# Optimization experiments

Measured on AMD Instinct MI355X. Metric: run time of the kernel, lower is better.

The kernel has to match this reference:

```python
"""Two-layer interleaved hybrid decoder trunk.

Layer 0 token mixer: Griffin recurrent block (width-4 causal depthwise conv + RG-LRU, GeLU gate branch).
Layer 1 token mixer: forgetting attention (FoX) with per-head data-dependent forget gates and QK-norm.
Every layer: macaron pair of half-step SwiGLU FFNs around the mixing sub-layer, and 4-head cross-attention
into a fixed set of memory tokens as a parallel head group of the mixing sub-layer (one combined input
projection, concatenation of head groups, one output projection).

Inputs:  x (BATCH, SEQ, D_MODEL) float32, mem (BATCH, 256, D_MODEL) float32, plus parameters.
Output:  (BATCH, SEQ, D_MODEL).
"""
import jax, jax.numpy as jnp
from jax import lax

D_MODEL = 1024
BATCH = 8
SEQ = 4096
DEPTH = 2

N_MEM = 256
HEAD_DIM = 64
MIX_HEADS = 12
MIX_WIDTH = MIX_HEADS * HEAD_DIM
MEM_HEADS = 4
MEM_WIDTH = MEM_HEADS * HEAD_DIM
CAT_WIDTH = MIX_WIDTH + MEM_WIDTH
D_FF = 2816
CONV_WIDTH = 4
LRU_C = 8.0
BLOCK_Q = 128
NORM_EPS = 1e-6
F32 = jnp.float32


def rmsnorm(x, g):
    xf = x.astype(F32)
    y = xf * lax.rsqrt(jnp.mean(xf * xf, axis=-1, keepdims=True) + NORM_EPS)
    return (y * g.astype(F32)).astype(x.dtype)


def swiglu(x, w_in, w_out):
    gate, up = jnp.split(x @ w_in, 2, axis=-1)
    return (jax.nn.silu(gate) * up) @ w_out


def memory_keys_values(mem, norm_g, w_kv, k_norm_g):
    B, N, _ = mem.shape
    k, v = jnp.split(rmsnorm(mem, norm_g) @ w_kv, 2, axis=-1)
    k = rmsnorm(k.reshape(B, N, MEM_HEADS, HEAD_DIM), k_norm_g)
    v = v.reshape(B, N, MEM_HEADS, HEAD_DIM)
    return k, v


def memory_cross_attention(q, mk, mv):
    B, S = q.shape[:2]
    s = jnp.einsum('bshd,bnhd->bhsn', q, mk, preferred_element_type=F32) * (HEAD_DIM ** -0.5)
    p = jax.nn.softmax(s, axis=-1)
    o = jnp.einsum('bhsn,bnhd->bshd', p.astype(mv.dtype), mv)
    return o.reshape(B, S, MEM_WIDTH)


def causal_depthwise_conv(u, w, b):
    S = u.shape[1]
    up = jnp.pad(u, ((0, 0), (CONV_WIDTH - 1, 0), (0, 0)))
    y = b
    for tap in range(CONV_WIDTH):
        y = y + up[:, tap:tap + S] * w[tap]
    return y


def _linear_recurrence_combine(c1, c2):
    a1, b1 = c1
    a2, b2 = c2
    return a1 * a2, a2 * b1 + b2


def rg_lru(xc, w_rg, b_rg, w_ig, b_ig, lam):
    B, S, W = xc.shape
    xh = xc.reshape(B, S, MIX_HEADS, HEAD_DIM)
    r = jax.nn.sigmoid(jnp.einsum('bshi,hij->bshj', xh, w_rg).reshape(B, S, W) + b_rg).astype(F32)
    gi = jax.nn.sigmoid(jnp.einsum('bshi,hij->bshj', xh, w_ig).reshape(B, S, W) + b_ig).astype(F32)
    log_a = -LRU_C * r * jax.nn.softplus(-lam.astype(F32))
    a = jnp.exp(log_a)
    bx = jnp.sqrt(-jnp.expm1(2.0 * log_a)) * (gi * xc.astype(F32))
    _, hs = lax.associative_scan(_linear_recurrence_combine, (a, bx), axis=1)
    return hs.astype(xc.dtype)


def forgetting_attention(q, k, v, f_logit, b_f, q_g, k_g):
    B, S, _ = q.shape
    q = rmsnorm(q.reshape(B, S, MIX_HEADS, HEAD_DIM), q_g).transpose(0, 2, 1, 3)
    k = rmsnorm(k.reshape(B, S, MIX_HEADS, HEAD_DIM), k_g).transpose(0, 2, 1, 3)
    v = v.reshape(B, S, MIX_HEADS, HEAD_DIM).transpose(0, 2, 1, 3)
    log_f = jax.nn.log_sigmoid(f_logit.astype(F32) + b_f.astype(F32))
    cum = jnp.cumsum(log_f, axis=1).transpose(0, 2, 1)
    nb = S // BLOCK_Q
    q_blocks = q.reshape(B, MIX_HEADS, nb, BLOCK_Q, HEAD_DIM).transpose(2, 0, 1, 3, 4)
    c_blocks = cum.reshape(B, MIX_HEADS, nb, BLOCK_Q).transpose(2, 0, 1, 3)
    key_pos = jnp.arange(S)
    scale = HEAD_DIM ** -0.5

    def one_block(args):
        qb, cb, bi = args
        s = jnp.einsum('bhqd,bhkd->bhqk', qb, k, preferred_element_type=F32) * scale
        s = s + cb[..., None] - cum[:, :, None, :]
        q_pos = bi * BLOCK_Q + jnp.arange(BLOCK_Q)
        s = jnp.where(key_pos[None, :] <= q_pos[:, None], s, -jnp.inf)
        p = jax.nn.softmax(s, axis=-1)
        return jnp.einsum('bhqk,bhkd->bhqd', p.astype(v.dtype), v)

    o = lax.map(one_block, (q_blocks, c_blocks, jnp.arange(nb)))
    return o.transpose(1, 0, 3, 2, 4).reshape(B, S, MIX_WIDTH)


def setup_inputs(seed: int = 0) -> dict:
    key = jax.random.key(seed)
    ks = iter(jax.random.split(key, 40))
    n_lru = (DEPTH + 1) // 2
    n_fox = DEPTH // 2

    def nrm(shape, fan_in):
        return jax.random.normal(next(ks), shape, F32) * (fan_in ** -0.5)

    def gain(shape):
        return 1.0 + 0.1 * jax.random.normal(next(ks), shape, F32)

    def small(shape, s=0.1):
        return s * jax.random.normal(next(ks), shape, F32)

    x = jax.random.normal(next(ks), (BATCH, SEQ, D_MODEL), F32)
    mem = jax.random.normal(next(ks), (BATCH, N_MEM, D_MODEL), F32)
    u = jax.random.uniform(next(ks), (n_lru, MIX_WIDTH), F32, minval=0.9, maxval=0.999)
    a0 = u ** (1.0 / LRU_C)
    lru_lambda = jnp.log(a0) - jnp.log1p(-a0)
    return {
        "x": x,
        "mem": mem,
        "mem_norm_g": gain((D_MODEL,)),
        "mem_w_kv": nrm((D_MODEL, 2 * MEM_WIDTH), D_MODEL),
        "mem_k_norm_g": gain((HEAD_DIM,)),
        "ffn1_norm_g": gain((DEPTH, D_MODEL)),
        "ffn1_w_in": nrm((DEPTH, D_MODEL, 2 * D_FF), D_MODEL),
        "ffn1_w_out": nrm((DEPTH, D_FF, D_MODEL), D_FF),
        "mix_norm_g": gain((DEPTH, D_MODEL)),
        "mix_w_out": nrm((DEPTH, CAT_WIDTH, D_MODEL), CAT_WIDTH),
        "memq_norm_g": gain((DEPTH, HEAD_DIM)),
        "ffn2_norm_g": gain((DEPTH, D_MODEL)),
        "ffn2_w_in": nrm((DEPTH, D_MODEL, 2 * D_FF), D_MODEL),
        "ffn2_w_out": nrm((DEPTH, D_FF, D_MODEL), D_FF),
        "lru_w_in": nrm((n_lru, D_MODEL, 2 * MIX_WIDTH + MEM_WIDTH), D_MODEL),
        "lru_conv_w": nrm((n_lru, CONV_WIDTH, MIX_WIDTH), CONV_WIDTH),
        "lru_conv_b": small((n_lru, MIX_WIDTH), 0.01),
        "lru_w_rg": nrm((n_lru, MIX_HEADS, HEAD_DIM, HEAD_DIM), HEAD_DIM),
        "lru_b_rg": small((n_lru, MIX_WIDTH)),
        "lru_w_ig": nrm((n_lru, MIX_HEADS, HEAD_DIM, HEAD_DIM), HEAD_DIM),
        "lru_b_ig": small((n_lru, MIX_WIDTH)),
        "lru_lambda": lru_lambda,
        "fox_w_in": nrm((n_fox, D_MODEL, 3 * MIX_WIDTH + MIX_HEADS + MEM_WIDTH), D_MODEL),
        "fox_b_f": jax.random.uniform(next(ks), (n_fox, MIX_HEADS), F32, minval=1.0, maxval=6.0),
        "fox_q_norm_g": gain((n_fox, HEAD_DIM)),
        "fox_k_norm_g": gain((n_fox, HEAD_DIM)),
    }


def reference(x, mem, mem_norm_g, mem_w_kv, mem_k_norm_g,
              ffn1_norm_g, ffn1_w_in, ffn1_w_out,
              mix_norm_g, mix_w_out, memq_norm_g,
              ffn2_norm_g, ffn2_w_in, ffn2_w_out,
              lru_w_in, lru_conv_w, lru_conv_b, lru_w_rg, lru_b_rg, lru_w_ig, lru_b_ig, lru_lambda,
              fox_w_in, fox_b_f, fox_q_norm_g, fox_k_norm_g):
    B, S, _ = x.shape
    mem_k, mem_v = memory_keys_values(mem, mem_norm_g, mem_w_kv, mem_k_norm_g)
    h = x
    for i in range(DEPTH):
        j = i // 2
        h = h + 0.5 * swiglu(rmsnorm(h, ffn1_norm_g[i]), ffn1_w_in[i], ffn1_w_out[i])
        hn = rmsnorm(h, mix_norm_g[i])
        if i % 2 == 0:
            x_br, g_br, q_mem = jnp.split(hn @ lru_w_in[j], [MIX_WIDTH, 2 * MIX_WIDTH], axis=-1)
            xc = causal_depthwise_conv(x_br, lru_conv_w[j], lru_conv_b[j])
            tok = rg_lru(xc, lru_w_rg[j], lru_b_rg[j], lru_w_ig[j], lru_b_ig[j], lru_lambda[j])
            tok = tok * jax.nn.gelu(g_br)
        else:
            q, k, v, f_logit, q_mem = jnp.split(
                hn @ fox_w_in[j],
                [MIX_WIDTH, 2 * MIX_WIDTH, 3 * MIX_WIDTH, 3 * MIX_WIDTH + MIX_HEADS], axis=-1)
            tok = forgetting_attention(q, k, v, f_logit, fox_b_f[j], fox_q_norm_g[j], fox_k_norm_g[j])
        q_mem = rmsnorm(q_mem.reshape(B, S, MEM_HEADS, HEAD_DIM), memq_norm_g[i])
        cross = memory_cross_attention(q_mem, mem_k, mem_v)
        h = h + jnp.concatenate([tok, cross], axis=-1) @ mix_w_out[i]
        h = h + 0.5 * swiglu(rmsnorm(h, ffn2_norm_g[i]), ffn2_w_in[i], ffn2_w_out[i])
    return h
```

## Files before the change

### kernel.hip

```cpp
#include <hip/hip_runtime.h>
#include <cstdio>
#include <cstdint>
namespace pg8 {
#define PG8_LAS __attribute__((address_space(3)))
typedef unsigned short bf16_t;
typedef short bf16x8 __attribute__((ext_vector_type(8)));
typedef float f32x4 __attribute__((ext_vector_type(4)));
typedef unsigned u32x4 __attribute__((ext_vector_type(4)));
constexpr int BM = 256, BK = 64, HALF = 128, HTB = HALF * BK * 2  , STAGE_BYTES = 8 * HTB, NXCD = 8, WGM = 8;

__host__ __device__ __forceinline__ int lds_byte(int r, int c) { const int st = (r >> 4) * 2 + (c >> 5), rr = r & 15, cc = c & 31, ob = rr * 64 + cc * 2; return st * 1024 + (ob ^ (((ob >> 9) & 1) << 5)); }
__host__ __device__ __forceinline__ void stage_rc(int b, int& R, int& C) { const int st = b / 1024, sb = b % 1024, swz = sb ^ (((sb >> 9) & 1) << 5); R = (st >> 1) * 16 + swz / 64; C = (st & 1) * 32 + (swz % 64) / 2; }
__host__ __device__ __forceinline__ int perm32(int rho) { const int n = rho >> 4, i = rho & 15; return 8 * (i >> 2) + 4 * n + (i & 3); }

struct Unit { int pm, pn; };
struct Gemm { const bf16_t* A; const bf16_t* Bt; int M, N, K; };

struct StaticOrder {
    int nM, nN, nwg, G, c;
    __host__ __device__ void init(int M, int N, int G_, int c_) { nM = M / BM; nN = N / BM; nwg = nM * nN; G = G_; c = c_; }
    __host__ __device__ bool next(int i, Unit& u) const {
        const long L = (long)i * G + c; if (L >= nwg) return false;
        int wgid = (int)L; { const int q = nwg / NXCD, r = nwg % NXCD, xcd = wgid % NXCD, off = wgid / NXCD; wgid = (xcd < r ? xcd * (q + 1) : r * (q + 1) + (xcd - r) * q) + off; }
        const int nig = WGM * nN, gid = wgid / nig, fm = gid * WGM, gsz = (nM - fm) < WGM ? (nM - fm) : WGM;
// ... 453 lines not shown
  #undef GAPA
  #undef GAPB
  #undef EX
  #undef VRD
  #undef KRD
  #undef STEP
  #undef ENDW
  {auto rr=__builtin_amdgcn_permlane32_swap(__float_as_uint(l_reg),__float_as_uint(l_reg),false,false);l_reg=__uint_as_float(rr[0])+__uint_as_float(rr[1]);}
  if(hi==0)wsf[32+r32]=l_reg;asm volatile("s_waitcnt lgkmcnt(0)":::"memory");
  float rli[16];
  #pragma unroll
  for(int r=0;r<16;++r)rli[r]=__builtin_amdgcn_rcpf(wsf[32+crow(r,hi)]);
  bf16*Ow=Ow0+(long)(wid*QBLK)*opitch;
  { bf16*stg=(bf16*)(shm+LDS_OST)+wid*2048;
    #pragma unroll
    for(int r=0;r<16;++r){const int orow=crow(r,hi);
      #pragma unroll
      for(int d0=0;d0<2;++d0)stg[orow*64+d0*32+r32]=__float2bfloat16(o[d0][r]*rli[r]);}
    asm volatile("s_waitcnt lgkmcnt(0)":::"memory");
    #pragma unroll
    for(int i=0;i<4;++i){const int row=i*8+(lane>>3),ch=lane&7; const u32x4 v=*(const u32x4*)(stg+row*64+ch*8); ATTN_STORE16(Ow+(long)row*opitch+ch*8,v);} }
  asm volatile("s_waitcnt lgkmcnt(0)\n\ts_barrier":::"memory");
  #undef CINIT
  #undef CINITH
  #undef DMA_K
  #undef DMA_V
  #undef CMASK
  #undef START
  #undef RESC
  #undef ROT
}
constexpr int ATTN_LDS_BYTES=LDS_BYTES;
#undef SBAR
#undef WAIT_BAR
}
#include <hip/hip_cooperative_groups.h>
namespace cg = cooperative_groups;

#define GAS __attribute__((address_space(1)))
#define LAS __attribute__((address_space(3)))
typedef unsigned short bf16;
typedef unsigned v4u __attribute__((ext_vector_type(4)));
typedef unsigned v2u __attribute__((ext_vector_type(2)));
typedef float f32x4 __attribute__((ext_vector_type(4)));
typedef float f32x16 __attribute__((ext_vector_type(16)));
typedef short bf16x8 __attribute__((ext_vector_type(8)));

constexpr int NWAVES = 8;
constexpr int BATCH = 8, SEQ = 4096, DM = 1024, M = BATCH * SEQ;
constexpr int NMEM = 256, MROWS = BATCH * NMEM;
constexpr int MIXW = 768, MEMW = 256, DFF = 2816, NH = 12, HD = 64;
constexpr int N_LRU = 2 * MIXW + MEMW;
constexpr int N_FOX_SRC = 3 * MIXW + NH + MEMW;
constexpr int N_FOX_GEMM = 2560;
constexpr int N_FOX = 2816;
constexpr float C2 = 0.125f * 1.4426950408889634f;
constexpr float LOG2E = 1.4426950408889634f;

constexpr size_t MiB = 1u << 20;
constexpr size_t WS_WRG = 1 * MiB, WS_WIG = 1 * MiB + 128 * 1024;
constexpr size_t WS_WKV = 2 * MiB, WS_WOUT0 = 3 * MiB, WS_WOUT1 = 5 * MiB, WS_WLRU = 7 * MiB, WS_WFOX = 11 * MiB;
constexpr size_t WS_W1 = 17 * MiB, W1_BYTES = 11 * MiB;
constexpr size_t WS_W2 = 61 * MiB, W2_BYTES = 5 * MiB + 512 * 1024;
constexpr size_t WS_MEMB = 83 * MiB, WS_MEMKV = 87 * MiB;
constexpr size_t WS_SSQ = 89 * MiB, WS_SSQM = 91 * MiB;
constexpr size_t WS_LOGF = 92 * MiB, WS_CK = 94 * MiB, WS_SUMM = 96 * MiB;
constexpr size_t WS_HB = 98 * MiB, WS_CAT = 162 * MiB, WS_R = 226 * MiB, WS_END = 402 * MiB;
constexpr size_t R_AL = (size_t)M * N_LRU * 2;
static_assert(R_AL + (size_t)M * MIXW * 2 <= 176 * MiB, "R region");

constexpr int RING_BYTES = 131072, LDS_BYTES = 147456, XS_OFF = RING_BYTES, MISC_OFF = RING_BYTES + 8192;
static_assert(attn_body::ATTN_LDS_BYTES <= RING_BYTES, "attention LDS");

__device__ __forceinline__ unsigned f2bf(float f) { unsigned u = __builtin_bit_cast(unsigned, f); return (u + 0x7fffu + ((u >> 16) & 1u)) >> 16; }
__device__ __forceinline__ unsigned pk2(float lo, float hi) { return f2bf(lo) | (f2bf(hi) << 16); }
__device__ __forceinline__ float bf_lo(unsigned w) { return __builtin_bit_cast(float, w << 16); }
__device__ __forceinline__ float bf_hi(unsigned w) { return __builtin_bit_cast(float, w & 0xffff0000u); }
__device__ __forceinline__ float wave_sum(float v) {
#pragma unroll
    for (int o = 1; o < 64; o <<= 1) v += __shfl_xor(v, o);
    return v;
}

typedef GAS unsigned gu32;
#define RLX_AGENT __ATOMIC_RELAXED, __HIP_MEMORY_SCOPE_AGENT
#define XB_TMO      128
#define XB_XCNT(j)  (256  + 64 * (j))
#define XB_XSUB(j)  (1280 + 64 * (j))
#define XB_XGEN(j)  (2304 + 64 * (j))
#define XB_TOP      3328
#define XB_TOPGEN   3392
#define XCD_BAR_WORDS 3456
#define XB_SPIN_CAP (1u << 18)

__device__ __forceinline__ unsigned xb_ld(unsigned* p)              { return __hip_atomic_load(p, __ATOMIC_RELAXED, __HIP_MEMORY_SCOPE_AGENT); }
__device__ __forceinline__ unsigned xb_add(unsigned* p, unsigned v) { return __hip_atomic_fetch_add(p, v, __ATOMIC_RELAXED, __HIP_MEMORY_SCOPE_AGENT); }
__device__ __forceinline__ unsigned xb_xcc_id() { return (unsigned)__builtin_amdgcn_s_getreg((3 << 11) | 20) & 0xFu; }
#define XB_SPIN(cond, bar) do { unsigned _sp = 0; while (cond) { __builtin_amdgcn_s_sleep(1); \
    if ((++_sp & 255u) == 0u) { if (xb_ld(&(bar)[XB_TMO])) break; if (_sp > XB_SPIN_CAP) { atomicAdd(&(bar)[XB_TMO], 1u); break; } } } } while (0)

struct XcdBarrier {
    unsigned* bar; unsigned x;
    volatile LAS unsigned* st;
};

__device__ __forceinline__ XcdBarrier xcd_barrier_post(unsigned* bar, volatile LAS unsigned* st) {
    XcdBarrier b; b.bar = bar; b.x = xb_xcc_id(); b.st = st;
    if (threadIdx.x == 0) (void)xb_add(&bar[XB_XCNT(b.x)], 1u);
    return b;
}
__device__ __forceinline__ void xcd_barrier_complete(unsigned* bar, unsigned x, unsigned& nloc, unsigned& nx) {
    const unsigned G = gridDim.x * gridDim.y * gridDim.z;
    unsigned sum, cnt, mine, sp = 0u;
    for (;;) {
        sum = 0u; cnt = 0u; mine = 0u;
#pragma unroll
        for (unsigned j = 0; j < 16; ++j) { const unsigned c = xb_ld(&bar[XB_XCNT(j)]); sum += c; cnt += (c > 0u) ? 1u : 0u; mine = (j == x) ? c : mine; }
        if (sum == G) break;
        __builtin_amdgcn_s_sleep(1);
        if ((++sp & 255u) == 0u) { if (xb_ld(&bar[XB_TMO])) break; if (sp > XB_SPIN_CAP) { atomicAdd(&bar[XB_TMO], 1u); break; } }
    }
    nloc = mine > 0u ? mine : 1u; nx = cnt > 0u ? cnt : 1u;
}

__device__ __forceinline__ void xcd_barrier(const XcdBarrier& b) {
    asm volatile("s_waitcnt vmcnt(0)" ::: "memory");
    __syncthreads();
    if (threadIdx.x == 0) {
        unsigned* bar = b.bar;
        __builtin_amdgcn_s_waitcnt(0);
        unsigned nloc = b.st[0], nx = b.st[1];
        if (nloc == 0u) { xcd_barrier_complete(bar, b.x, nloc, nx); b.st[0] = nloc; b.st[1] = nx; }
        const unsigned old = xb_add(&bar[XB_XSUB(b.x)], 1u);
        const unsigned gen = old / nloc;
        if (old + 1u == (gen + 1u) * nloc) {
            __builtin_amdgcn_fence(__ATOMIC_RELEASE, "agent");
            asm volatile("s_waitcnt vmcnt(0)" ::: "memory");
            const unsigned og = xb_add(&bar[XB_TOP], 1u);
            const unsigned tg = og / nx;
            if (og + 1u == (tg + 1u) * nx) xb_add(&bar[XB_TOPGEN], 1u);
            else XB_SPIN(xb_ld(&bar[XB_TOPGEN]) == tg, bar);
            __builtin_amdgcn_fence(__ATOMIC_ACQUIRE, "agent");
            xb_add(&bar[XB_XGEN(b.x)], 1u);
            asm volatile("s_waitcnt vmcnt(0)" ::: "memory");
        } else {
            XB_SPIN(xb_ld(&bar[XB_XGEN(b.x)]) == gen, bar);
            __builtin_amdgcn_fence(__ATOMIC_ACQUIRE, "agent");
            asm volatile("s_waitcnt vmcnt(0)" ::: "memory");
        }
    }
    __syncthreads();
}

__device__ __forceinline__ void item_load(const float* W, int Nsrc, const float* g, int src0, int nvalid, int k0, int lane, float (&v)[32]) {
    const int n = lane & 31, kh = lane >> 5; const bool ok = n < nvalid; const float* wp = W + (size_t)(k0 + kh) * Nsrc + src0 + n;
#pragma unroll
    for (int i = 0; i < 32; ++i) v[i] = ok ? wp[(size_t)(2 * i) * Nsrc] : 0.f;
    if (g) {
#pragma unroll
        for (int i = 0; i < 32; ++i) v[i] *= g[k0 + 2 * i + kh]; }
}
__device__ __forceinline__ void item_store(const float (&v)[32], bf16* Bt, int K, int n0, int k0, LAS float* scr, int lane) {
    { const int n = lane & 31, kh = lane >> 5;
#pragma unroll
      for (int i = 0; i < 32; ++i) scr[(2 * i + kh) * 33 + n] = v[i]; }
    asm volatile("s_waitcnt lgkmcnt(0)" ::: "memory");
    const int c = lane & 7;
#pragma unroll
    for (int j = 0; j < 4; ++j) { const int n = (lane >> 3) + 8 * j; const LAS float* s = scr + (8 * c) * 33 + n;
        v4u o; o.x = pk2(s[0 * 33], s[1 * 33]); o.y = pk2(s[2 * 33], s[3 * 33]); o.z = pk2(s[4 * 33], s[5 * 33]); o.w = pk2(s[6 * 33], s[7 * 33]);
        *(v4u*)(Bt + (size_t)(n0 + n) * K + k0 + 8 * c) = o; }
    asm volatile("s_waitcnt lgkmcnt(0)" ::: "memory");
}
__device__ __forceinline__ void granule_map(int mode, int gr, int& src0, int& nvalid) {
    const int n0 = gr * 32; nvalid = 32;
    if (mode == 0) { src0 = n0; return; }
    const int tile = n0 >> 8, L = n0 & 255;
    if (mode == 1) { src0 = (L < 128) ? (128 * tile + L) : (DFF + 128 * tile + (L - 128)); return; }
    const int a = 64 * ((L >> 5) & 3) + 32 * (L >> 7);
    const int lc = 256 * tile + a;
    if (mode == 2) { src0 = lc; return; }
    if (lc < 3 * MIXW) { src0 = lc; return; }
    if (lc < 3 * MIXW + MEMW) { src0 = lc + NH; return; }
    if (lc == 3 * MIXW + MEMW) { src0 = 3 * MIXW; nvalid = NH; return; }
    src0 = 0; nvalid = 0;
}
__device__ __forceinline__ void convert_weight(const float* W, int K, int Nsrc, int Ndst, const float* g, bf16* Bt, int mode, LAS float* scr, int lane, int gw, int NGW) {
    const int nk = K / 64, ngr = Ndst / 32, items = nk * ngr;
    for (int it = gw; it < items; it += 2 * NGW) {
        const int it2 = it + NGW; const bool two = it2 < items;
        const int gr = it % ngr, kb = it / ngr, gr2 = two ? it2 % ngr : gr, kb2 = two ? it2 / ngr : kb;
        int src0, nvalid, src02, nvalid2; granule_map(mode, gr, src0, nvalid); granule_map(mode, gr2, src02, nvalid2);
        float va[32], vb[32];
        item_load(W, Nsrc, g, src0, nvalid, kb * 64, lane, va);
        if (two) item_load(W, Nsrc, g, src02, nvalid2, kb2 * 64, lane, vb);
        item_store(va, Bt, K, gr * 32, kb * 64, scr, lane);
        if (two) item_store(vb, Bt, K, gr2 * 32, kb2 * 64, scr, lane);
    }
}
__device__ __forceinline__ void row_to_bf16_ssq(const float* xrow, bf16* orow, float* ssqrow, int lane) {
    const f32x4* xr = (const f32x4*)xrow + lane; f32x4 v[4]; float s = 0.f;
#pragma unroll
    for (int j = 0; j < 4; ++j) { v[j] = xr[64 * j]; s += (v[j][0] * v[j][0] + v[j][1] * v[j][1]) + (v[j][2] * v[j][2] + v[j][3] * v[j][3]); }
    s = wave_sum(s);
    v2u* o8 = (v2u*)orow + lane;
#pragma unroll
    for (int j = 0; j < 4; ++j) { v2u w; w.x = pk2(v[j][0], v[j][1]); w.y = pk2(v[j][2], v[j][3]); o8[64 * j] = w; }
    if (lane < 4) ssqrow[lane] = (lane == 0) ? s : 0.f;
}

__device__ __forceinline__ void rows4_to_bf16_ssq(const float* x, bf16* o, float* ssq, int m0, int stride, int lane) {
    f32x4 v[4][4];
#pragma unroll
    for (int r = 0; r < 4; ++r)
#pragma unroll
        for (int j = 0; j < 4; ++j) v[r][j] = ((const f32x4*)(x + (size_t)(m0 + r * stride) * DM) + lane)[64 * j];
#pragma unroll
    for (int r = 0; r < 4; ++r) { const int m = m0 + r * stride; float s = 0.f;
#pragma unroll
        for (int j = 0; j < 4; ++j) s += (v[r][j][0] * v[r][j][0] + v[r][j][1] * v[r][j][1]) + (v[r][j][2] * v[r][j][2] + v[r][j][3] * v[r][j][3]);
        s = wave_sum(s);
        v2u* o8 = (v2u*)(o + (size_t)m * DM) + lane;
#pragma unroll
        for (int j = 0; j < 4; ++j) { v2u w; w.x = pk2(v[r][j][0], v[r][j][1]); w.y = pk2(v[r][j][2], v[r][j][3]); o8[64 * j] = w; }
        if (lane < 4) ssq[(size_t)m * 4 + lane] = (lane == 0) ? s : 0.f; }
}

namespace lru {
constexpr int XCS = 68;
constexpr int XC_BYTES = 32 * XCS * 4;
constexpr int OFF_WS = NWAVES * XC_BYTES;
constexpr int OFF_CARRY = OFF_WS + NWAVES * 64 * 2 * 4;
__device__ __forceinline__ int crow(int r, int hi) { return (r & 3) + 8 * (r >> 2) + 4 * hi; }
__device__ __forceinline__ float sigm(float x) { return __builtin_amdgcn_rcpf(1.0f + __builtin_amdgcn_exp2f(-x * LOG2E)); }

__device__ __forceinline__ void unit_a(int b, int h, int c, const bf16* P, const float* conv_w, const float* conv_b, const bf16* WrgT, const bf16* WigT,
                                       const float* b_rg, const float* b_ig, const float* lam, bf16* cat, bf16* AL, float* summ, LAS unsigned char* lds) {
    int tid_ = threadIdx.x; asm volatile("" : "+v"(tid_)); const int tid = tid_, lane = tid & 63, r32 = lane & 31, hi = lane >> 5; const int w = __builtin_amdgcn_readfirstlane(tid >> 6);
    const int t0 = c * 256 + w * 32; const long row0 = (long)b * SEQ + t0;
    LAS float* xc = (LAS float*)(lds + w * XC_BYTES);
    bf16x8 afr[4];
#pragma unroll
    for (int kk = 0; kk < 4; ++kk) {
        const int ch0 = 16 * kk + 8 * hi, gch = h * HD + ch0;
        f32x4 a0 = *(const f32x4*)(conv_b + gch), a1 = *(const f32x4*)(conv_b + gch + 4);
#pragma unroll
        for (int tap = 0; tap < 4; ++tap) {
            const int tt = t0 + r32 - 3 + tap;
            if (tt >= 0) {
                const v4u xv = *(const v4u*)(P + (size_t)(row0 + r32 - 3 + tap) * N_LRU + gch);
                const f32x4 w0 = *(const f32x4*)(conv_w + tap * MIXW + gch), w1 = *(const f32x4*)(conv_w + tap * MIXW + gch + 4);
                a0[0] += w0[0] * bf_lo(xv.x); a0[1] += w0[1] * bf_hi(xv.x); a0[2] += w0[2] * bf_lo(xv.y); a0[3] += w0[3] * bf_hi(xv.y);
                a1[0] += w1[0] * bf_lo(xv.z); a1[1] += w1[1] * bf_hi(xv.z); a1[2] += w1[2] * bf_lo(xv.w); a1[3] += w1[3] * bf_hi(xv.w);
            }
        }
        *(LAS f32x4*)(xc + r32 * XCS + ch0) = a0; *(LAS f32x4*)(xc + r32 * XCS + ch0 + 4) = a1;
        v4u pk; pk.x = pk2(a0[0], a0[1]); pk.y = pk2(a0[2], a0[3]); pk.z = pk2(a1[0], a1[1]); pk.w = pk2(a1[2], a1[3]);
        afr[kk] = __builtin_bit_cast(bf16x8, pk);
    }
    f32x16 acc[2][2];
#pragma unroll
    for (int g = 0; g < 2; ++g)
#pragma unroll
        for (int jt = 0; jt < 2; ++jt) { f32x16 z = {}; const bf16* WT = (g == 0 ? WrgT : WigT) + (size_t)((h * HD + 32 * jt + r32) * HD + 8 * hi);
#pragma unroll
            for (int kk = 0; kk < 4; ++kk) { const bf16x8 bfr = *(const bf16x8*)(WT + 16 * kk); z = __builtin_amdgcn_mfma_f32_32x32x16_bf16(afr[kk], bfr, z, 0, 0, 0); }
            acc[g][jt] = z; }
    asm volatile("s_waitcnt lgkmcnt(0)" ::: "memory"); __builtin_amdgcn_wave_barrier();
#pragma unroll
    for (int jt = 0; jt < 2; ++jt) {
        const int gch = h * HD + 32 * jt + r32;
        const float brg = b_rg[gch], big = b_ig[gch], sp = log1pf(expf(-lam[gch]));
#pragma unroll
        for (int r = 0; r < 16; ++r) {
            const float xcv = xc[crow(r, hi) * XCS + 32 * jt + r32];
            const float rg = sigm(acc[0][jt][r] + brg), ig = sigm(acc[1][jt][r] + big);
            const float la = -8.0f * rg * sp, a = __builtin_amdgcn_exp2f(la * LOG2E);
            const float x2 = 2.0f * la;
            const float em = (x2 > -0.25f) ? x2 * (1.0f + x2 * 0.5f * (1.0f + x2 * (1.0f / 3.0f) * (1.0f + x2 * 0.25f * (1.0f + x2 * 0.2f)))) : (a * a - 1.0f);
            acc[0][jt][r] = a; acc[1][jt][r] = __builtin_sqrtf(fmaxf(-em, 0.f)) * ig * xcv;
        }
    }
    asm volatile("s_waitcnt lgkmcnt(0)" ::: "memory"); __builtin_amdgcn_wave_barrier();
    LAS float* wsA = (LAS float*)(lds + OFF_WS);
#pragma unroll
    for (int jt = 0; jt < 2; ++jt) {
        float AG[4], HG[4];
#pragma unroll
        for (int q = 0; q < 4; ++q) { float A = 1.f, H = 0.f;
#pragma unroll
            for (int i = 0; i < 4; ++i) { const int r = 4 * q + i; const float a = acc[0][jt][r], bx = acc[1][jt][r]; H = a * H + bx; A = A * a; acc[1][jt][r] = H; acc[0][jt][r] = A; }
            AG[q] = A; HG[q] = H; }
        float Ac = 1.f, Hc = 0.f, cinA[4], cinH[4];
#pragma unroll
        for (int q = 0; q < 4; ++q) {
            const float pA = __shfl_xor(AG[q], 32), pH = __shfl_xor(HG[q], 32);
            const float fA = hi ? pA : AG[q], fH = hi ? pH : HG[q], sA = hi ? AG[q] : pA, sH = hi ? HG[q] : pH;
            const float A0 = Ac, H0 = Hc;
            Hc = fA * Hc + fH; Ac = Ac * fA;
            cinA[q] = hi ? Ac : A0; cinH[q] = hi ? Hc : H0;
            Hc = sA * Hc + sH; Ac = Ac * sA;
        }
#pragma unroll
        for (int r = 0; r < 16; ++r) { const int q = r >> 2; acc[1][jt][r] += acc[0][jt][r] * cinH[q]; acc[0][jt][r] *= cinA[q]; }
        if (hi == 0) { wsA[(w * 64 + 32 * jt + r32) * 2 + 0] = Ac; wsA[(w * 64 + 32 * jt + r32) * 2 + 1] = Hc; }
    }
    __syncthreads();
#pragma unroll
    for (int jt = 0; jt < 2; ++jt) {
        const int ch = 32 * jt + r32; float Ain = 1.f, Hin = 0.f, At = 1.f, Ht = 0.f;
#pragma unroll
        for (int w2 = 0; w2 < NWAVES; ++w2) { const float A = wsA[(w2 * 64 + ch) * 2 + 0], H = wsA[(w2 * 64 + ch) * 2 + 1];
            if (w2 == w) { Ain = At; Hin = Ht; }
            Ht = A * Ht + H; At = At * A; }
        if (w == NWAVES - 1 && hi == 0) { float* sp = summ + (size_t)(((b * NH + h) * 16 + c) * 2) * 64; sp[ch] = At; sp[64 + ch] = Ht; }
#pragma unroll
        for (int r = 0; r < 16; ++r) { acc[1][jt][r] += acc[0][jt][r] * Hin; acc[0][jt][r] *= Ain; }
    }
    LAS bf16* stg = (LAS bf16*)xc;
#pragma unroll
    for (int jt = 0; jt < 2; ++jt)
#pragma unroll
        for (int r = 0; r < 16; ++r) { const int tt = crow(r, hi), ch = 32 * jt + r32; stg[tt * 64 + ch] = (bf16)f2bf(acc[1][jt][r]); stg[2048 + tt * 64 + ch] = (bf16)f2bf(acc[0][jt][r]); }
    asm volatile("s_waitcnt lgkmcnt(0)" ::: "memory"); __builtin_amdgcn_wave_barrier();
#pragma unroll
    for (int i = 0; i < 4; ++i) { const int row = i * 8 + (lane >> 3), chk = lane & 7;
        const v4u hv = *(const LAS v4u*)(stg + row * 64 + chk * 8), av = *(const LAS v4u*)(stg + 2048 + row * 64 + chk * 8);
        *(v4u*)(cat + (size_t)(row0 + row) * DM + h * HD + chk * 8) = hv;
        *(v4u*)(AL + (size_t)(row0 + row) * MIXW + h * HD + chk * 8) = av; }
    __syncthreads();
}
__device__ __forceinline__ void unit_b(int b, int h, int c, const bf16* P, const bf16* AL, const float* summ, bf16* cat, LAS unsigned char* lds) {
    int tid_ = threadIdx.x; asm volatile("" : "+v"(tid_)); const int tid = tid_; LAS float* carry = (LAS float*)(lds + OFF_CARRY);
    if (tid < 64) { float Hc = 0.f; const float* sp = summ + (size_t)((b * NH + h) * 16) * 2 * 64;
        for (int c2 = 0; c2 < c; ++c2) { const float A = sp[c2 * 128 + tid], H = sp[c2 * 128 + 64 + tid]; Hc = A * Hc + H; }
        carry[tid] = Hc; }
    __syncthreads();
    const long R0 = (long)b * SEQ + c * 256;
#pragma unroll
    for (int i = 0; i < 4; ++i) { const int idx = tid + 512 * i, row = idx >> 3, chk = idx & 7;
        bf16* cp = cat + (size_t)(R0 + row) * DM + h * HD + chk * 8;
        const v4u hv = *(const v4u*)cp, av = *(const v4u*)(AL + (size_t)(R0 + row) * MIXW + h * HD + chk * 8), gv = *(const v4u*)(P + (size_t)(R0 + row) * N_LRU + MIXW + h * HD + chk * 8);
        const f32x4 c0 = *(const LAS f32x4*)(carry + chk * 8), c1 = *(const LAS f32x4*)(carry + chk * 8 + 4);
        float o[8];
#define LRU_B1(k, hw, aw, gw_, cc) { const float hh = hw + aw * cc; const float gg = gw_; const float u2 = 1.5957691216f * (gg + 0.044715f * gg * gg * gg); o[k] = hh * gg * sigm(u2); }
        LRU_B1(0, bf_lo(hv.x), bf_lo(av.x), bf_lo(gv.x), c0[0]) LRU_B1(1, bf_hi(hv.x), bf_hi(av.x), bf_hi(gv.x), c0[1])
        LRU_B1(2, bf_lo(hv.y), bf_lo(av.y), bf_lo(gv.y), c0[2]) LRU_B1(3, bf_hi(hv.y), bf_hi(av.y), bf_hi(gv.y), c0[3])
        LRU_B1(4, bf_lo(hv.z), bf_lo(av.z), bf_lo(gv.z), c1[0]) LRU_B1(5, bf_hi(hv.z), bf_hi(av.z), bf_hi(gv.z), c1[1])
        LRU_B1(6, bf_lo(hv.w), bf_lo(av.w), bf_lo(gv.w), c1[2]) LRU_B1(7, bf_hi(hv.w), bf_hi(av.w), bf_hi(gv.w), c1[3])
#undef LRU_B1
        v4u ov; ov.x = pk2(o[0], o[1]); ov.y = pk2(o[2], o[3]); ov.z = pk2(o[4], o[5]); ov.w = pk2(o[6], o[7]);
        *(v4u*)cp = ov; }
    __syncthreads();
}
}

__device__ __forceinline__ void fgate_unit(int u, const bf16* hb, const bf16* Wf, const float* ssq, const float* bf, float* logf) {
    int tid_ = threadIdx.x; asm volatile("" : "+v"(tid_)); const int lane = tid_ & 63, r32 = lane & 31, hi = lane >> 5; const int w = __builtin_amdgcn_readfirstlane(tid_ >> 6);
    if (w >= 4) return;
    const int row0 = u * 128 + w * 32;
    const bf16* ap = hb + (size_t)(row0 + r32) * DM + 8 * hi; const bf16* bp = Wf + (size_t)r32 * DM + 8 * hi;
    f32x16 acc = {};
#pragma unroll 8
    for (int kk = 0; kk < 64; ++kk) { const bf16x8 a = *(const bf16x8*)(ap + 16 * kk), b = *(const bf16x8*)(bp + 16 * kk); acc = __builtin_amdgcn_mfma_f32_32x32x16_bf16(a, b, acc, 0, 0, 0); }
    if (r32 < NH) { const float bfe = bf[r32];
#pragma unroll
        for (int r = 0; r < 16; ++r) { const int row = row0 + (r & 3) + 8 * (r >> 2) + 4 * hi; const f32x4 p = *(const f32x4*)(ssq + (size_t)row * 4);
            const float rs = __builtin_amdgcn_rsqf(((p[0] + p[1]) + (p[2] + p[3])) * (1.0f / 1024.0f) + 1e-6f);
            const float x = acc[r] * rs + bfe; const float ls = fminf(x, 0.f) - log1pf(__expf(-fabsf(x)));
            logf[(size_t)((row >> 12) * NH + r32) * SEQ + (row & 4095)] = ls; } }
}

__device__ __forceinline__ void cumsum_unit(const float* logf, float* ck2, int s, LAS unsigned char* lds) {
    int tid_ = threadIdx.x; asm volatile("" : "+v"(tid_)); const int tid = tid_, lane = tid & 63, w = tid >> 6; LAS float* wt = (LAS float*)lds;
    const f32x4* src = (const f32x4*)(logf + (size_t)s * SEQ) + tid * 2; f32x4 a = src[0], b = src[1];
    a[1] += a[0]; a[2] += a[1]; a[3] += a[2]; b[0] += a[3]; b[1] += b[0]; b[2] += b[1]; b[3] += b[2];
    float tot = b[3], inc = tot;
#pragma unroll
    for (int o = 1; o < 64; o <<= 1) { const float t = __shfl_up(inc, o); if (lane >= o) inc += t; }
    if (lane == 63) wt[w] = inc;
    __syncthreads();
    float off = inc - tot;
    for (int w2 = 0; w2 < w; ++w2) off += wt[w2];
    f32x4* dst = (f32x4*)(ck2 + (size_t)s * SEQ) + tid * 2;
    dst[0] = (a + off) * LOG2E; dst[1] = (b + off) * LOG2E;
    __syncthreads();
}

__device__ __forceinline__ const float* inp(int i) { unsigned off = (unsigned)i * 8u; asm volatile("" : "+s"(off));
    return *(const float* const __attribute__((address_space(4)))*)((const __attribute__((address_space(4))) char*)__builtin_amdgcn_kernarg_segment_ptr() + off); }
#define IN_x inp(0)
#define IN_mem inp(1)
#define IN_mem_norm_g inp(2)
#define IN_mem_w_kv inp(3)
#define IN_mem_k_norm_g inp(4)
#define IN_ffn1_norm_g inp(5)
#define IN_ffn1_w_in inp(6)
#define IN_ffn1_w_out inp(7)
#define IN_mix_norm_g inp(8)
#define IN_mix_w_out inp(9)
#define IN_memq_norm_g inp(10)
#define IN_ffn2_norm_g inp(11)
#define IN_ffn2_w_in inp(12)
#define IN_ffn2_w_out inp(13)
#define IN_lru_w_in inp(14)
#define IN_lru_conv_w inp(15)
#define IN_lru_conv_b inp(16)
#define IN_lru_w_rg inp(17)
#define IN_lru_b_rg inp(18)
#define IN_lru_w_ig inp(19)
#define IN_lru_b_ig inp(20)
#define IN_lru_lambda inp(21)
#define IN_fox_w_in inp(22)
#define IN_fox_b_f inp(23)
#define IN_fox_q_norm_g inp(24)
#define IN_fox_k_norm_g inp(25)
#ifndef PROBE_DUP_G1
#define PROBE_DUP_G1 0
#endif
#ifndef PROBE_SYNCS
#define PROBE_SYNCS 0
#endif
#ifndef PROBE_DUP_PRO
#define PROBE_DUP_PRO 0
#endif
#ifndef PROBE_DUP_MIX0
#define PROBE_DUP_MIX0 0
#endif
#ifndef PROBE_DUP_MIX
#define PROBE_DUP_MIX 0
#endif
struct Args { const float* in[26]; float* out; unsigned char* ws; };
#define PHASE_BEGIN int bxl = blockIdx.x, Gl = gridDim.x; asm volatile("" : "+s"(bxl), "+s"(Gl)); const int vcul = (Gl % 8 == 0) ? (bxl % 8) * (Gl / 8) + bxl / 8 : bxl; unsigned char* const wsl = (unsigned char*)inp(27); (void)vcul; (void)wsl
#define WSP(T, off) ((T*)(wsl + (off)))
__global__ void __launch_bounds__(NWAVES * 64, 2) mega_fwd(Args args) {
    extern __shared__ __attribute__((aligned(16))) unsigned char lds[];
    cg::grid_group grid = cg::this_grid();
    LAS unsigned char* L = (LAS unsigned char*)lds;
    {
        PHASE_BEGIN; const int tid = threadIdx.x;
        if (bxl == 0) for (int i = tid; i < XCD_BAR_WORDS; i += NWAVES * 64) ((unsigned*)wsl)[i] = 0u;
        if (tid < 2) ((volatile LAS unsigned*)(L + MISC_OFF))[tid] = 0u;
        __syncthreads();
    }
    for (int rep_ = 0; rep_ < 1 + PROBE_DUP_PRO; ++rep_) {
        PHASE_BEGIN; int tid_ = threadIdx.x; asm volatile("" : "+v"(tid_)); const int lane = tid_ & 63, wave = __builtin_amdgcn_readfirstlane(tid_ >> 6);
        LAS float* scr = (LAS float*)(L + wave * 16384);
        const int gw = vcul * NWAVES + wave, NGW = Gl * NWAVES;
#pragma unroll 1
        for (int s = 0; s < 4; ++s) { const int l = s >> 1, f = s & 1;
            const float* win = (f ? IN_ffn2_w_in : IN_ffn1_w_in) + (size_t)l * DM * 2 * DFF; const float* wout = (f ? IN_ffn2_w_out : IN_ffn1_w_out) + (size_t)l * DFF * DM; const float* g = (f ? IN_ffn2_norm_g : IN_ffn1_norm_g) + l * DM;
            convert_weight(win, DM, 2 * DFF, 2 * DFF, g, (bf16*)(wsl + WS_W1 + s * W1_BYTES), 1, scr, lane, gw, NGW);
            convert_weight(wout, DFF, DM, DM, nullptr, (bf16*)(wsl + WS_W2 + s * W2_BYTES), 0, scr, lane, gw, NGW); }
        convert_weight(IN_lru_w_in, DM, N_LRU, N_LRU, IN_mix_norm_g, WSP(bf16, WS_WLRU), 2, scr, lane, gw, NGW);
        convert_weight(IN_fox_w_in, DM, N_FOX_SRC, N_FOX, IN_mix_norm_g + DM, WSP(bf16, WS_WFOX), 3, scr, lane, gw, NGW);
        convert_weight(IN_mix_w_out, DM, DM, DM, nullptr, WSP(bf16, WS_WOUT0), 0, scr, lane, gw, NGW);
        convert_weight(IN_mix_w_out + (size_t)DM * DM, DM, DM, DM, nullptr, WSP(bf16, WS_WOUT1), 0, scr, lane, gw, NGW);
        convert_weight(IN_mem_w_kv, DM, 2 * MEMW, 2 * MEMW, IN_mem_norm_g, WSP(bf16, WS_WKV), 2, scr, lane, gw, NGW);
        { const float* wrg = IN_lru_w_rg; const float* wig = IN_lru_w_ig; bf16* WrgT = WSP(bf16, WS_WRG); bf16* WigT = WSP(bf16, WS_WIG);
          for (int e = gw * 64 + lane; e < NH * HD * HD; e += NGW * 64) { const int hh = e / (HD * HD), j = (e / HD) % HD, i = e % HD;
            WrgT[e] = (bf16)f2bf(wrg[(hh * HD + i) * HD + j]); WigT[e] = (bf16)f2bf(wig[(hh * HD + i) * HD + j]); } }
        { const float* x = IN_x; bf16* hb = WSP(bf16, WS_HB); float* ssq = WSP(float, WS_SSQ);
          int m = gw;
          for (; m + 3 * NGW < M; m += 4 * NGW) rows4_to_bf16_ssq(x, hb, ssq, m, NGW, lane);
          for (; m < M; m += NGW) row_to_bf16_ssq(x + (size_t)m * DM, hb + (size_t)m * DM, ssq + (size_t)m * 4, lane); }
        { const float* mem = IN_mem; bf16* memb = WSP(bf16, WS_MEMB); float* ssqm = WSP(float, WS_SSQM);
          for (int m = gw; m < MROWS; m += NGW) row_to_bf16_ssq(mem + (size_t)m * DM, memb + (size_t)m * DM, ssqm + (size_t)m * 4, lane); }
    }
    grid.sync();
    const XcdBarrier bar = xcd_barrier_post((unsigned*)inp(27), (volatile LAS unsigned*)(L + MISC_OFF));

#pragma unroll 1
    for (int layer_ = 0; layer_ < 2; ++layer_) {
#pragma unroll 1
        for (int f_ = 0; f_ < 2; ++f_) {
            int layer = layer_, f = f_; asm volatile("" : "+s"(layer), "+s"(f));
            if (f == 1) {
                { PHASE_BEGIN;
                  pg8::Gemm g{WSP(bf16, WS_HB), layer ? WSP(bf16, WS_WFOX) : WSP(bf16, WS_WLRU), M, layer ? N_FOX_GEMM : N_LRU, DM}; pg8::StaticOrder S; S.init(M, layer ? N_FOX_GEMM : N_LRU, Gl, bxl);
                  const float* mq = IN_memq_norm_g;
                  pg8::EpiHead E = layer ? pg8::EpiHead{WSP(bf16, WS_R), N_FOX, WSP(float, WS_SSQ), 0, 3, 3, 6, 9, 10, -1, IN_fox_q_norm_g, IN_fox_k_norm_g, mq + HD, C2, 1.f, C2, nullptr, nullptr}
                                         : pg8::EpiHead{WSP(bf16, WS_R), N_LRU, WSP(float, WS_SSQ), 6, 7, 0, 0, 0, 0, -1, mq, nullptr, nullptr, C2, 1.f, 1.f, nullptr, nullptr};
                  pg8::gemm_phase<pg8::EpiHead, pg8::StaticOrder, true, true>(L, g, S, E); }
                if (layer == 0) {
                  PHASE_BEGIN; const int nfull = (M / 256 * (N_LRU / 256)) % Gl; const bool spread = (nfull > 0 && Gl - nfull >= 16);
                  const int c = spread ? ((bxl >= nfull && bxl < nfull + 16) ? bxl - nfull : (1 << 28)) : bxl;
                  pg8::Gemm g{WSP(bf16, WS_MEMB), WSP(bf16, WS_WKV), MROWS, 2 * MEMW, DM}; pg8::StaticOrder S; S.init(MROWS, 2 * MEMW, spread ? 16 : Gl, c);
                  pg8::EpiHead E{WSP(bf16, WS_MEMKV), 2 * MEMW, WSP(float, WS_SSQM), 0, 1, 0, 0, 0, 0, -1, IN_mem_k_norm_g, nullptr, nullptr, 1.f, 1.f, 1.f, nullptr, nullptr};
                  pg8::gemm_phase<pg8::EpiHead, pg8::StaticOrder, true, true>(L, g, S, E); }
                if (layer) { PHASE_BEGIN;
                  for (int u = vcul; u < M / 128; u += Gl) fgate_unit(u, WSP(bf16, WS_HB), WSP(bf16, WS_WFOX) + (size_t)N_FOX_GEMM * DM, WSP(float, WS_SSQ), IN_fox_b_f, WSP(float, WS_LOGF)); }
                xcd_barrier(bar);
                if (layer == 0) {
                    for (int rep_ = 0; rep_ < 1 + PROBE_DUP_MIX + PROBE_DUP_MIX0; ++rep_) {
                    { PHASE_BEGIN;
                      for (int u = vcul; u < BATCH * NH * 16; u += Gl) { const int c = u & 15, bh = u >> 4;
                        lru::unit_a(bh / NH, bh % NH, c, WSP(bf16, WS_R), IN_lru_conv_w, IN_lru_conv_b, WSP(bf16, WS_WRG), WSP(bf16, WS_WIG), IN_lru_b_rg, IN_lru_b_ig, IN_lru_lambda, WSP(bf16, WS_CAT), WSP(bf16, WS_R + R_AL), WSP(float, WS_SUMM), L); } }
                    { PHASE_BEGIN; bf16* R = WSP(bf16, WS_R); bf16* memKV = WSP(bf16, WS_MEMKV); bf16* cat = WSP(bf16, WS_CAT);
                      for (int u = vcul; u < BATCH * 4 * 16; u += Gl) { const int b = u >> 6, hm = (u >> 4) & 3, qb = u & 15;
                        attn_body::attn_unit<false, 24>((const attn_body::bf16*)(R + (size_t)(b * SEQ + qb * 256) * N_LRU + 2 * MIXW + hm * HD), N_LRU,
                            (const attn_body::bf16*)(memKV + (size_t)(b * NMEM) * 2 * MEMW + hm * HD), (const attn_body::bf16*)(memKV + (size_t)(b * NMEM) * 2 * MEMW + MEMW + hm * HD), 2 * MEMW,
                            (attn_body::bf16*)(cat + (size_t)(b * SEQ + qb * 256) * DM + MIXW + hm * HD), DM, 4, nullptr, (char*)lds); } }
                    }
                    xcd_barrier(bar);
                    { PHASE_BEGIN;
                      for (int u = vcul; u < BATCH * NH * 16; u += Gl) { const int c = u & 15, bh = u >> 4; lru::unit_b(bh / NH, bh % NH, c, WSP(bf16, WS_R), WSP(bf16, WS_R + R_AL), WSP(float, WS_SUMM), WSP(bf16, WS_CAT), L); } }
                    xcd_barrier(bar);
                } else {
                    { PHASE_BEGIN; for (int s = bxl; s < BATCH * NH; s += Gl) cumsum_unit(WSP(float, WS_LOGF), WSP(float, WS_CK), s, L); }
                    xcd_barrier(bar);
                    for (int rep_ = 0; rep_ < 1 + PROBE_DUP_MIX; ++rep_) {
                    { PHASE_BEGIN; bf16* R = WSP(bf16, WS_R); bf16* cat = WSP(bf16, WS_CAT); const float* ck2 = WSP(float, WS_CK);
                      for (int p = vcul; p < BATCH * NH * 8; p += Gl) { const int bh = p >> 3, s = p & 7, b = bh / NH, h = bh % NH;
#pragma unroll 1
                        for (int k = 0; k < 2; ++k) { const int qb = k ? 15 - s : s;
                            attn_body::attn_unit<true, 24>((const attn_body::bf16*)(R + (size_t)(b * SEQ + qb * 256) * N_FOX + h * HD), N_FOX,
                                (const attn_body::bf16*)(R + (size_t)(b * SEQ) * N_FOX + MIXW + h * HD), (const attn_body::bf16*)(R + (size_t)(b * SEQ) * N_FOX + 2 * MIXW + h * HD), N_FOX,
                                (attn_body::bf16*)(cat + (size_t)(b * SEQ + qb * 256) * DM + h * HD), DM, 4 * qb + 4, ck2 + (size_t)bh * SEQ, (char*)lds); } } }
                    { PHASE_BEGIN; bf16* R = WSP(bf16, WS_R); bf16* memKV = WSP(bf16, WS_MEMKV); bf16* cat = WSP(bf16, WS_CAT);
                      for (int u = vcul; u < BATCH * 4 * 16; u += Gl) { const int b = u >> 6, hm = (u >> 4) & 3, qb = u & 15;
                        attn_body::attn_unit<false, 24>((const attn_body::bf16*)(R + (size_t)(b * SEQ + qb * 256) * N_FOX + 3 * MIXW + hm * HD), N_FOX,
                            (const attn_body::bf16*)(memKV + (size_t)(b * NMEM) * 2 * MEMW + hm * HD), (const attn_body::bf16*)(memKV + (size_t)(b * NMEM) * 2 * MEMW + MEMW + hm * HD), 2 * MEMW,
                            (attn_body::bf16*)(cat + (size_t)(b * SEQ + qb * 256) * DM + MIXW + hm * HD), DM, 4, nullptr, (char*)lds); } }
                    }
                    xcd_barrier(bar);
                }
                { PHASE_BEGIN;
                  pg8::Gemm g{WSP(bf16, WS_CAT), (const bf16*)(wsl + (layer ? WS_WOUT1 : WS_WOUT0)), M, DM, DM}; pg8::StaticOrder S; S.init(M, DM, Gl, bxl);
                  pg8::EpiRes<false> E{WSP(bf16, WS_HB), nullptr, WSP(float, WS_SSQ), (LAS float*)(L + XS_OFF)};
                  pg8::gemm_phase<pg8::EpiRes<false>, pg8::StaticOrder, true, true>(L, g, S, E); }
                xcd_barrier(bar);
            }
            const int s = layer * 2 + f;
            { PHASE_BEGIN;
              pg8::Gemm g{WSP(bf16, WS_HB), (const bf16*)(wsl + WS_W1 + s * W1_BYTES), M, 2 * DFF, DM}; pg8::StaticOrder S; S.init(M, 2 * DFF, Gl, bxl);
              pg8::EpiSwiglu E{WSP(bf16, WS_R), WSP(float, WS_SSQ)};
              for (int rep_ = 0; rep_ < 1 + PROBE_DUP_G1; ++rep_) { pg8::gemm_phase<pg8::EpiSwiglu, pg8::StaticOrder, true, true>(L, g, S, E); if (PROBE_DUP_G1) xcd_barrier(bar); } }
            xcd_barrier(bar);
            for (int rep_ = 0; rep_ < PROBE_SYNCS; ++rep_) xcd_barrier(bar);
            { PHASE_BEGIN; float* out = (float*)inp(26);
              pg8::Gemm g{WSP(bf16, WS_R), (const bf16*)(wsl + WS_W2 + s * W2_BYTES), M, DM, DFF}; pg8::StaticOrder S; S.init(M, DM, Gl, bxl);
              const bool last = (s == 3);
              pg8::EpiRes<true> E{WSP(bf16, WS_HB), last ? out : nullptr, WSP(float, WS_SSQ), (LAS float*)(L + XS_OFF)};
              pg8::gemm_phase<pg8::EpiRes<true>, pg8::StaticOrder, true, true>(L, g, S, E); }
            if (s != 3) xcd_barrier(bar);
        }
    }
}

extern "C" void kernel_launch(void* const* d_in, const int* in_sizes, int n_in, void* d_out, int out_size, void* d_ws, size_t ws_size, hipStream_t stream) {
    static int grid = 0;
    if (grid == 0) {
        if (n_in != 26 || in_sizes[0] != M * DM || out_size != M * DM || ws_size < WS_END) { fprintf(stderr, "kernel_launch: unexpected shapes (n_in %d, in0 %d, out %d, ws %zu)\n", n_in, n_in > 0 ? in_sizes[0] : -1, out_size, ws_size); grid = -1; return; }
        int dev = 0, cus = 0, per_cu = 0;
        if (hipGetDevice(&dev) != hipSuccess || hipDeviceGetAttribute(&cus, hipDeviceAttributeMultiprocessorCount, dev) != hipSuccess) { grid = -1; return; }
        if (hipFuncSetAttribute((const void*)mega_fwd, hipFuncAttributeMaxDynamicSharedMemorySize, LDS_BYTES) != hipSuccess) { fprintf(stderr, "kernel_launch: hipFuncSetAttribute failed\n"); grid = -1; return; }
        if (hipOccupancyMaxActiveBlocksPerMultiprocessor(&per_cu, (const void*)mega_fwd, NWAVES * 64, LDS_BYTES) != hipSuccess || per_cu < 1) { fprintf(stderr, "kernel_launch: occupancy query says %d\n", per_cu); per_cu = 1; }
        (void)hipGetLastError();
        grid = cus * 1;
    }
    if (grid < 0) return;
    Args a{};
    for (int i = 0; i < 26; ++i) a.in[i] = (const float*)d_in[i];
    a.out = (float*)d_out; a.ws = (unsigned char*)d_ws;
    void* params[] = {&a};
    hipError_t e = hipLaunchCooperativeKernel((const void*)mega_fwd, dim3(grid), dim3(NWAVES * 64), params, LDS_BYTES, stream);
    if (e != hipSuccess) fprintf(stderr, "kernel_launch: cooperative launch failed: %s (grid %d)\n", hipGetErrorString(e), grid);
}
```

Measured before the change: 3.091 ms.

## Replace prologue grid.sync with XCD barrier and hoist memory KV GEMM

Barrier words are now zeroed by a host-side memset before launch rather than inside the kernel. The prologue grid.sync is replaced by the XCD barrier (grid.sync remains only as a fallback), and the memory K/V projection GEMM moves out of the layer-0 mixer phase into its own phase right after the prologue. The weight-conversion loop drops its two-item batching and the 4-row prologue conversion loop is simplified back to one row per iteration. The aim is cheaper synchronisation and a cleaner schedule, at the cost of an extra memset launch, an extra full barrier phase, and less load-level parallelism in the prologue conversions.

```diff
diff --git a/kernel.hip b/kernel.hip
--- a/kernel.hip
+++ b/kernel.hip
@@ -629,16 +629,13 @@
     __syncthreads();
 }
 
-__device__ __forceinline__ void item_load(const float* W, int Nsrc, const float* g, int src0, int nvalid, int k0, int lane, float (&v)[32]) {
-    const int n = lane & 31, kh = lane >> 5; const bool ok = n < nvalid; const float* wp = W + (size_t)(k0 + kh) * Nsrc + src0 + n;
-#pragma unroll
-    for (int i = 0; i < 32; ++i) v[i] = ok ? wp[(size_t)(2 * i) * Nsrc] : 0.f;
-    if (g) {
+__device__ __forceinline__ void transpose_item(const float* W, int K, int Nsrc, const float* g, bf16* Bt, int n0, int src0, int nvalid, int k0, LAS float* scr, int lane) {
+    { const int n = lane & 31, kh = lane >> 5; const bool ok = n < nvalid; const float* wp = W + (size_t)(k0 + kh) * Nsrc + src0 + n; float v[32];
+#pragma unroll
+      for (int i = 0; i < 32; ++i) v[i] = ok ? wp[(size_t)(2 * i) * Nsrc] : 0.f;
+      if (g) {
 #pragma unroll
         for (int i = 0; i < 32; ++i) v[i] *= g[k0 + 2 * i + kh]; }
-}
-__device__ __forceinline__ void item_store(const float (&v)[32], bf16* Bt, int K, int n0, int k0, LAS float* scr, int lane) {
-    { const int n = lane & 31, kh = lane >> 5;
 #pragma unroll
       for (int i = 0; i < 32; ++i) scr[(2 * i + kh) * 33 + n] = v[i]; }
     asm volatile("s_waitcnt lgkmcnt(0)" ::: "memory");
@@ -664,16 +661,8 @@
 }
 __device__ __forceinline__ void convert_weight(const float* W, int K, int Nsrc, int Ndst, const float* g, bf16* Bt, int mode, LAS float* scr, int lane, int gw, int NGW) {
     const int nk = K / 64, ngr = Ndst / 32, items = nk * ngr;
-    for (int it = gw; it < items; it += 2 * NGW) {
-        const int it2 = it + NGW; const bool two = it2 < items;
-        const int gr = it % ngr, kb = it / ngr, gr2 = two ? it2 % ngr : gr, kb2 = two ? it2 / ngr : kb;
-        int src0, nvalid, src02, nvalid2; granule_map(mode, gr, src0, nvalid); granule_map(mode, gr2, src02, nvalid2);
-        float va[32], vb[32];
-        item_load(W, Nsrc, g, src0, nvalid, kb * 64, lane, va);
-        if (two) item_load(W, Nsrc, g, src02, nvalid2, kb2 * 64, lane, vb);
-        item_store(va, Bt, K, gr * 32, kb * 64, scr, lane);
-        if (two) item_store(vb, Bt, K, gr2 * 32, kb2 * 64, scr, lane);
-    }
+    for (int it = gw; it < items; it += NGW) { const int gr = it % ngr, kb = it / ngr; int src0, nvalid; granule_map(mode, gr, src0, nvalid);
+        transpose_item(W, K, Nsrc, g, Bt, gr * 32, src0, nvalid, kb * 64, scr, lane); }
 }
 __device__ __forceinline__ void row_to_bf16_ssq(const float* xrow, bf16* orow, float* ssqrow, int lane) {
     const f32x4* xr = (const f32x4*)xrow + lane; f32x4 v[4]; float s = 0.f;
@@ -684,23 +673,6 @@
 #pragma unroll
     for (int j = 0; j < 4; ++j) { v2u w; w.x = pk2(v[j][0], v[j][1]); w.y = pk2(v[j][2], v[j][3]); o8[64 * j] = w; }
     if (lane < 4) ssqrow[lane] = (lane == 0) ? s : 0.f;
-}
-
-__device__ __forceinline__ void rows4_to_bf16_ssq(const float* x, bf16* o, float* ssq, int m0, int stride, int lane) {
-    f32x4 v[4][4];
-#pragma unroll
-    for (int r = 0; r < 4; ++r)
-#pragma unroll
-        for (int j = 0; j < 4; ++j) v[r][j] = ((const f32x4*)(x + (size_t)(m0 + r * stride) * DM) + lane)[64 * j];
-#pragma unroll
-    for (int r = 0; r < 4; ++r) { const int m = m0 + r * stride; float s = 0.f;
-#pragma unroll
-        for (int j = 0; j < 4; ++j) s += (v[r][j][0] * v[r][j][0] + v[r][j][1] * v[r][j][1]) + (v[r][j][2] * v[r][j][2] + v[r][j][3] * v[r][j][3]);
-        s = wave_sum(s);
-        v2u* o8 = (v2u*)(o + (size_t)m * DM) + lane;
-#pragma unroll
-        for (int j = 0; j < 4; ++j) { v2u w; w.x = pk2(v[r][j][0], v[r][j][1]); w.y = pk2(v[r][j][2], v[r][j][3]); o8[64 * j] = w; }
-        if (lane < 4) ssq[(size_t)m * 4 + lane] = (lane == 0) ? s : 0.f; }
 }
 
 namespace lru {
@@ -915,11 +887,11 @@
     cg::grid_group grid = cg::this_grid();
     LAS unsigned char* L = (LAS unsigned char*)lds;
     {
-        PHASE_BEGIN; const int tid = threadIdx.x;
-        if (bxl == 0) for (int i = tid; i < XCD_BAR_WORDS; i += NWAVES * 64) ((unsigned*)wsl)[i] = 0u;
+        const int tid = threadIdx.x;
         if (tid < 2) ((volatile LAS unsigned*)(L + MISC_OFF))[tid] = 0u;
         __syncthreads();
     }
+    const XcdBarrier bar = xcd_barrier_post((unsigned*)inp(27), (volatile LAS unsigned*)(L + MISC_OFF));
     for (int rep_ = 0; rep_ < 1 + PROBE_DUP_PRO; ++rep_) {
         PHASE_BEGIN; int tid_ = threadIdx.x; asm volatile("" : "+v"(tid_)); const int lane = tid_ & 63, wave = __builtin_amdgcn_readfirstlane(tid_ >> 6);
         LAS float* scr = (LAS float*)(L + wave * 16384);
@@ -938,15 +910,19 @@
           for (int e = gw * 64 + lane; e < NH * HD * HD; e += NGW * 64) { const int hh = e / (HD * HD), j = (e / HD) % HD, i = e % HD;
             WrgT[e] = (bf16)f2bf(wrg[(hh * HD + i) * HD + j]); WigT[e] = (bf16)f2bf(wig[(hh * HD + i) * HD + j]); } }
         { const float* x = IN_x; bf16* hb = WSP(bf16, WS_HB); float* ssq = WSP(float, WS_SSQ);
-          int m = gw;
-          for (; m + 3 * NGW < M; m += 4 * NGW) rows4_to_bf16_ssq(x, hb, ssq, m, NGW, lane);
-          for (; m < M; m += NGW) row_to_bf16_ssq(x + (size_t)m * DM, hb + (size_t)m * DM, ssq + (size_t)m * 4, lane); }
+          for (int m = gw; m < M; m += NGW) row_to_bf16_ssq(x + (size_t)m * DM, hb + (size_t)m * DM, ssq + (size_t)m * 4, lane); }
         { const float* mem = IN_mem; bf16* memb = WSP(bf16, WS_MEMB); float* ssqm = WSP(float, WS_SSQM);
           for (int m = gw; m < MROWS; m += NGW) row_to_bf16_ssq(mem + (size_t)m * DM, memb + (size_t)m * DM, ssqm + (size_t)m * 4, lane); }
     }
-    grid.sync();
-    const XcdBarrier bar = xcd_barrier_post((unsigned*)inp(27), (volatile LAS unsigned*)(L + MISC_OFF));
-
+    if (inp(27) == nullptr) grid.sync();
+    xcd_barrier(bar);
+
+    {
+        PHASE_BEGIN;
+        pg8::Gemm g{WSP(bf16, WS_MEMB), WSP(bf16, WS_WKV), MROWS, 2 * MEMW, DM}; pg8::StaticOrder S; S.init(MROWS, 2 * MEMW, Gl, bxl);
+        pg8::EpiHead E{WSP(bf16, WS_MEMKV), 2 * MEMW, WSP(float, WS_SSQM), 0, 1, 0, 0, 0, 0, -1, IN_mem_k_norm_g, nullptr, nullptr, 1.f, 1.f, 1.f, nullptr, nullptr};
+        pg8::gemm_phase<pg8::EpiHead, pg8::StaticOrder, true, true>(L, g, S, E);
+    }
 #pragma unroll 1
     for (int layer_ = 0; layer_ < 2; ++layer_) {
 #pragma unroll 1
@@ -958,12 +934,6 @@
                   const float* mq = IN_memq_norm_g;
                   pg8::EpiHead E = layer ? pg8::EpiHead{WSP(bf16, WS_R), N_FOX, WSP(float, WS_SSQ), 0, 3, 3, 6, 9, 10, -1, IN_fox_q_norm_g, IN_fox_k_norm_g, mq + HD, C2, 1.f, C2, nullptr, nullptr}
                                          : pg8::EpiHead{WSP(bf16, WS_R), N_LRU, WSP(float, WS_SSQ), 6, 7, 0, 0, 0, 0, -1, mq, nullptr, nullptr, C2, 1.f, 1.f, nullptr, nullptr};
-                  pg8::gemm_phase<pg8::EpiHead, pg8::StaticOrder, true, true>(L, g, S, E); }
-                if (layer == 0) {
-                  PHASE_BEGIN; const int nfull = (M / 256 * (N_LRU / 256)) % Gl; const bool spread = (nfull > 0 && Gl - nfull >= 16);
-                  const int c = spread ? ((bxl >= nfull && bxl < nfull + 16) ? bxl - nfull : (1 << 28)) : bxl;
-                  pg8::Gemm g{WSP(bf16, WS_MEMB), WSP(bf16, WS_WKV), MROWS, 2 * MEMW, DM}; pg8::StaticOrder S; S.init(MROWS, 2 * MEMW, spread ? 16 : Gl, c);
-                  pg8::EpiHead E{WSP(bf16, WS_MEMKV), 2 * MEMW, WSP(float, WS_SSQM), 0, 1, 0, 0, 0, 0, -1, IN_mem_k_norm_g, nullptr, nullptr, 1.f, 1.f, 1.f, nullptr, nullptr};
                   pg8::gemm_phase<pg8::EpiHead, pg8::StaticOrder, true, true>(L, g, S, E); }
                 if (layer) { PHASE_BEGIN;
                   for (int u = vcul; u < M / 128; u += Gl) fgate_unit(u, WSP(bf16, WS_HB), WSP(bf16, WS_WFOX) + (size_t)N_FOX_GEMM * DM, WSP(float, WS_SSQ), IN_fox_b_f, WSP(float, WS_LOGF)); }
@@ -1037,6 +1007,7 @@
         grid = cus * 1;
     }
     if (grid < 0) return;
+    if (hipMemsetAsync(d_ws, 0, XCD_BAR_WORDS * sizeof(unsigned), stream) != hipSuccess) { fprintf(stderr, "kernel_launch: hipMemsetAsync of the barrier words failed\n"); return; }
     Args a{};
     for (int i = 0; i < 26; ++i) a.in[i] = (const float*)d_in[i];
     a.out = (float*)d_out; a.ws = (unsigned char*)d_ws;
```

Result: no change. 3.038 ms (median of 2 runs) (-1.7%).
